# Optimization experiments

Measured on AMD Instinct MI355X. Metric: run time of the kernel, lower is better.

## Reference

```python
"""One inference step (DEPTH layers) of a hybrid decoder with Hymba-style parallel head groups.

Each layer:
  adaLN modulation from c: (shift, scale, gate) for the mixing and the channel sub-layer
  mixing sub-layer (sandwich norm): RMSNorm -> modulate -> ONE combined input projection whose columns
    are partitioned into [q | k | v | gMLP u | gMLP v]; head group A = sliding-window GQA (window 128) with
    learned per-head sinks and a shared T5 relative-position bias, in banded 128-blocks; head group B =
    chunked causal gMLP spatial gating (chunks of 128, per-head 128x128 lower-triangular W_s);
    per-group RMSNorm, concat, ONE output projection -> RMSNorm -> gated residual add
  channel sub-layer (sandwich norm): RMSNorm -> modulate -> squared-ReLU MLP -> RMSNorm -> gated residual add

Inputs: x_prompt (BATCH, SEQ, D_MODEL), x_sample (DEC_BATCH, DEC_SEQ, D_MODEL),
  cache_k / cache_v (DEPTH, DEC_BATCH, min(WINDOW, PAST_LEN), N_KV_HEADS, HEAD_DIM): last window rows of
  the sliding-window attention, chronological (oldest first), positions PAST_LEN-W .. PAST_LEN-1,
  c_prompt (BATCH, D_MODEL), c_sample (DEC_BATCH, D_MODEL), then the weights.
Output tuple:
  y_prompt (BATCH, SEQ, D_MODEL)
  y_sample (DEC_BATCH, DEC_SEQ, D_MODEL)
  new_k_prompt, new_v_prompt (DEPTH, BATCH, min(WINDOW, SEQ), N_KV_HEADS, HEAD_DIM)   window buffer left by the prompt
  new_k_sample, new_v_sample (DEPTH, DEC_BATCH, DEC_SEQ, N_KV_HEADS, HEAD_DIM)      rows appended by the sample tokens
  gmlp_v_sample (DEPTH, DEC_BATCH, DEC_SEQ, GMLP_HEADS, GMLP_HEAD_DIM)             normalised v rows of the new open chunk
"""
import math, functools
import jax, jax.numpy as jnp
from jax import lax


D_MODEL = 2048
BATCH = 4
SEQ = 2048
DEPTH = 1
DEC_BATCH = 128
DEC_SEQ = 4
PAST_LEN = 8192

HEAD_DIM = 64
ATTN_WIDTH = D_MODEL // 2
N_HEADS = ATTN_WIDTH // HEAD_DIM
N_KV_HEADS = max(1, N_HEADS // 8)
GROUP = N_HEADS // N_KV_HEADS
WINDOW = 128
BLOCK = 128
GMLP_WIDTH = D_MODEL - ATTN_WIDTH
GMLP_HEADS = 8
GMLP_HEAD_DIM = GMLP_WIDTH // GMLP_HEADS
CHUNK = 128
D_FF = 4 * D_MODEL
NUM_BUCKETS = 32
MAX_DISTANCE = 128
EPS = 1e-6

Q_COLS = N_HEADS * HEAD_DIM
KV_COLS = N_KV_HEADS * HEAD_DIM
IN_COLS = Q_COLS + 2 * KV_COLS + 2 * GMLP_WIDTH
SPLITS = (Q_COLS, Q_COLS + KV_COLS, Q_COLS + 2 * KV_COLS, Q_COLS + 2 * KV_COLS + GMLP_WIDTH)


def rmsnorm(x, gain):
    x32 = x.astype(jnp.float32)
    y = x32 * lax.rsqrt(jnp.mean(x32 * x32, axis=-1, keepdims=True) + EPS)
    return (y * gain.astype(jnp.float32)).astype(x.dtype)


def adaln_params(c, w_ada, b_ada):
    mod = jax.nn.silu(c) @ w_ada + b_ada
    return jnp.split(mod[:, None, :], 6, axis=-1)


def t5_bucket(dist):
    n = jnp.maximum(dist, 0)
    max_exact = NUM_BUCKETS // 2
    nf = jnp.maximum(n, 1).astype(jnp.float32)
    large = max_exact + (jnp.log(nf / max_exact) / math.log(MAX_DISTANCE / max_exact)
                         * (NUM_BUCKETS - max_exact)).astype(jnp.int32)
    large = jnp.minimum(large, NUM_BUCKETS - 1)
    return jnp.where(n < max_exact, n, large)


def rel_bias(dist, rel_table):
    b = rel_table[t5_bucket(dist)].astype(jnp.float32)
    b = jnp.transpose(b, (2, 0, 1))
    return b.reshape(N_KV_HEADS, GROUP, dist.shape[0], dist.shape[1])


def sink_attend(q, k, v, bias, valid, sinks):
    scale = HEAD_DIM ** -0.5
    logits = jnp.einsum('...qkgd,...jkd->...kgqj', q, k).astype(jnp.float32) * scale + bias
    logits = jnp.where(valid, logits, -1e30)
    sink = sinks.astype(jnp.float32).reshape(N_KV_HEADS, GROUP)[:, :, None, None]
    m = jnp.maximum(jnp.max(logits, axis=-1, keepdims=True), sink)
    p = jnp.exp(logits - m)
    probs = p / (jnp.sum(p, axis=-1, keepdims=True) + jnp.exp(sink - m))
    return jnp.einsum('...kgqj,...jkd->...qkgd', probs.astype(v.dtype), v)


def attention_prompt(q, k, v, rel_table, sinks):
    B, S = q.shape[:2]
    nb = S // BLOCK
    qb = q.reshape(B, nb, BLOCK, N_KV_HEADS, GROUP, HEAD_DIM)
    pad = ((0, 0), (BLOCK, 0), (0, 0), (0, 0))
    k_prev = jnp.pad(k, pad)[:, :S].reshape(B, nb, BLOCK, N_KV_HEADS, HEAD_DIM)
    v_prev = jnp.pad(v, pad)[:, :S].reshape(B, nb, BLOCK, N_KV_HEADS, HEAD_DIM)
    kb = jnp.concatenate([k_prev, k.reshape(B, nb, BLOCK, N_KV_HEADS, HEAD_DIM)], axis=2)
    vb = jnp.concatenate([v_prev, v.reshape(B, nb, BLOCK, N_KV_HEADS, HEAD_DIM)], axis=2)
    qi = jnp.arange(BLOCK)[:, None]
    kj = jnp.arange(2 * BLOCK)[None, :]
    dist = BLOCK + qi - kj
    key_pos = jnp.arange(nb)[:, None, None] * BLOCK - BLOCK + kj[None]
    valid = (dist >= 0) & (dist < WINDOW) & (key_pos >= 0)
    out = sink_attend(qb, kb, vb, rel_bias(dist, rel_table), valid[:, None, None], sinks)
    return out.reshape(B, S, ATTN_WIDTH)


def attention_sample(q, k, v, cache_k, cache_v, rel_table, sinks):
    DB, T = q.shape[:2]
    W = cache_k.shape[1]
    kk = jnp.concatenate([cache_k, k], axis=1)
    vv = jnp.concatenate([cache_v, v], axis=1)
    dist = W + jnp.arange(T)[:, None] - jnp.arange(W + T)[None, :]
    valid = (dist >= 0) & (dist < WINDOW)
    out = sink_attend(q, kk, vv, rel_bias(dist, rel_table), valid, sinks)
    return out.reshape(DB, T, ATTN_WIDTH)


def gmlp_spatial_gate(u, v, w_s, b_s, v_gain):
    B, S, _ = u.shape
    L = min(S, CHUNK)
    n = S // L
    u = u.reshape(B, n, L, GMLP_HEADS, GMLP_HEAD_DIM)
    v = rmsnorm(v.reshape(B, n, L, GMLP_HEADS, GMLP_HEAD_DIM), v_gain)
    w = jnp.tril(w_s[:, :L, :L])
    mixed = jnp.einsum('hij,bnjhc->bnihc', w, v) + jnp.transpose(b_s[:, :L])[None, None, :, :, None]
    out = (u * mixed).reshape(B, S, GMLP_WIDTH)
    return out, v.reshape(B, S, GMLP_HEADS, GMLP_HEAD_DIM)


def trunk_layer(x, c, attend, w_ada, b_ada, g_pre_mix, w_in, gmlp_v_gain, gmlp_w_s, gmlp_b_s,
                g_attn_out, g_gmlp_out, w_out, g_post_mix, g_pre_ff, w_ff1, w_ff2, g_post_ff):
    B, S, _ = x.shape
    sh_m, sc_m, gt_m, sh_f, sc_f, gt_f = adaln_params(c, w_ada, b_ada)
    h = rmsnorm(x, g_pre_mix) * (1 + sc_m) + sh_m
    q, k, v, gu, gv = jnp.split(h @ w_in, SPLITS, axis=-1)
    q = q.reshape(B, S, N_KV_HEADS, GROUP, HEAD_DIM)
    k = k.reshape(B, S, N_KV_HEADS, HEAD_DIM)
    v = v.reshape(B, S, N_KV_HEADS, HEAD_DIM)
    attn_out = attend(q, k, v)
    gmlp_out, v_rows = gmlp_spatial_gate(jax.nn.gelu(gu), jax.nn.gelu(gv), gmlp_w_s, gmlp_b_s, gmlp_v_gain)
    merged = jnp.concatenate([rmsnorm(attn_out, g_attn_out), rmsnorm(gmlp_out, g_gmlp_out)], axis=-1)
    x = x + gt_m * rmsnorm(merged @ w_out, g_post_mix)
    h = rmsnorm(x, g_pre_ff) * (1 + sc_f) + sh_f
    f = jnp.square(jax.nn.relu(h @ w_ff1)) @ w_ff2
    x = x + gt_f * rmsnorm(f, g_post_ff)
    return x, k, v, v_rows


def setup_inputs(seed: int = 0) -> dict:
    key = jax.random.key(seed)
    ks = jax.random.split(key, 24)
    f32 = jnp.float32

    def nrm(k, shape, scale):
        return jax.random.normal(k, shape, f32) * scale

    cw = min(WINDOW, PAST_LEN)
    d_s = D_MODEL ** -0.5
    return {
        'x_prompt': nrm(ks[0], (BATCH, SEQ, D_MODEL), 1.0),
        'x_sample': nrm(ks[1], (DEC_BATCH, DEC_SEQ, D_MODEL), 1.0),
        'cache_k': nrm(ks[2], (DEPTH, DEC_BATCH, cw, N_KV_HEADS, HEAD_DIM), 1.0),
        'cache_v': nrm(ks[3], (DEPTH, DEC_BATCH, cw, N_KV_HEADS, HEAD_DIM), 1.0),
        'c_prompt': nrm(ks[4], (BATCH, D_MODEL), 1.0),
        'c_sample': nrm(ks[5], (DEC_BATCH, D_MODEL), 1.0),
        'rel_bias_table': nrm(ks[6], (NUM_BUCKETS, N_HEADS), 0.5),
        'w_ada': nrm(ks[7], (DEPTH, D_MODEL, 6 * D_MODEL), 0.5 * d_s),
        'b_ada': nrm(ks[8], (DEPTH, 6 * D_MODEL), 0.02),
        'g_pre_mix': 1.0 + nrm(ks[9], (DEPTH, D_MODEL), 0.05),
        'w_in': nrm(ks[10], (DEPTH, D_MODEL, IN_COLS), d_s),
        'attn_sinks': nrm(ks[11], (DEPTH, N_HEADS), 1.0),
        'gmlp_v_gain': 1.0 + nrm(ks[12], (DEPTH, GMLP_HEADS, GMLP_HEAD_DIM), 0.05),
        'gmlp_w_s': nrm(ks[13], (DEPTH, GMLP_HEADS, CHUNK, CHUNK), CHUNK ** -0.5),
        'gmlp_b_s': 1.0 + nrm(ks[14], (DEPTH, GMLP_HEADS, CHUNK), 0.05),
        'g_attn_out': 1.0 + nrm(ks[15], (DEPTH, ATTN_WIDTH), 0.05),
        'g_gmlp_out': 1.0 + nrm(ks[16], (DEPTH, GMLP_WIDTH), 0.05),
        'w_out': nrm(ks[17], (DEPTH, D_MODEL, D_MODEL), d_s),
        'g_post_mix': 1.0 + nrm(ks[18], (DEPTH, D_MODEL), 0.05),
        'g_pre_ff': 1.0 + nrm(ks[19], (DEPTH, D_MODEL), 0.05),
        'w_ff1': nrm(ks[20], (DEPTH, D_MODEL, D_FF), d_s),
        'w_ff2': nrm(ks[21], (DEPTH, D_FF, D_MODEL), D_FF ** -0.5),
        'g_post_ff': 1.0 + nrm(ks[22], (DEPTH, D_MODEL), 0.05),
    }


def reference(x_prompt, x_sample, cache_k, cache_v, c_prompt, c_sample, rel_bias_table, w_ada, b_ada,
              g_pre_mix, w_in, attn_sinks, gmlp_v_gain, gmlp_w_s, gmlp_b_s, g_attn_out, g_gmlp_out,
              w_out, g_post_mix, g_pre_ff, w_ff1, w_ff2, g_post_ff):
    y_p, y_s = x_prompt, x_sample
    kp_rows, vp_rows, ks_rows, vs_rows, gv_rows = [], [], [], [], []
    cw_prompt = min(WINDOW, x_prompt.shape[1])
    for l in range(DEPTH):
        weights = (w_ada[l], b_ada[l], g_pre_mix[l], w_in[l], gmlp_v_gain[l], gmlp_w_s[l], gmlp_b_s[l],
                   g_attn_out[l], g_gmlp_out[l], w_out[l], g_post_mix[l], g_pre_ff[l], w_ff1[l], w_ff2[l],
                   g_post_ff[l])
        attend_p = functools.partial(attention_prompt, rel_table=rel_bias_table, sinks=attn_sinks[l])
        attend_s = functools.partial(attention_sample, cache_k=cache_k[l], cache_v=cache_v[l],
                                     rel_table=rel_bias_table, sinks=attn_sinks[l])
        y_p, k_p, v_p, _ = trunk_layer(y_p, c_prompt, attend_p, *weights)
        y_s, k_s, v_s, gv_s = trunk_layer(y_s, c_sample, attend_s, *weights)
        kp_rows.append(k_p[:, k_p.shape[1] - cw_prompt:])
        vp_rows.append(v_p[:, v_p.shape[1] - cw_prompt:])
        ks_rows.append(k_s)
        vs_rows.append(v_s)
        gv_rows.append(gv_s)
    new_k_prompt = jnp.stack(kp_rows, axis=0)
    new_v_prompt = jnp.stack(vp_rows, axis=0)
    new_k_sample = jnp.stack(ks_rows, axis=0)
    new_v_sample = jnp.stack(vs_rows, axis=0)
    gmlp_v_sample = jnp.stack(gv_rows, axis=0)
    return (y_p, y_s, new_k_prompt, new_v_prompt, new_k_sample, new_v_sample, gmlp_v_sample)
```

## Files before the change

kernel.hip:

```cpp
#include <hip/hip_runtime.h>
#include <hip/hip_cooperative_groups.h>
#include <cstdio>
#include <cstdint>
#include <cmath>
namespace cg = cooperative_groups;

#ifndef MK_N_LAUNCHES
#define MK_N_LAUNCHES 1
#endif
#ifndef MK_CG_SYNC
#define MK_CG_SYNC 0
#endif

namespace pg8 {
#define PG8_LAS __attribute__((address_space(3)))
typedef unsigned short bf16_t;
typedef short bf16x8 __attribute__((ext_vector_type(8)));
typedef float f32x4 __attribute__((ext_vector_type(4)));
typedef unsigned u32x4 __attribute__((ext_vector_type(4)));
typedef unsigned u32x2 __attribute__((ext_vector_type(2)));
constexpr int BM = 256, BK = 64, HALF = 128, HTB = HALF * BK * 2, STAGE_BYTES = 8 * HTB, NXCD = 8, WGM = 8;

__host__ __device__ __forceinline__ int lds_byte(int r, int c) { const int st = (r >> 4) * 2 + (c >> 5), rr = r & 15, cc = c & 31, ob = rr * 64 + cc * 2; return st * 1024 + (ob ^ (((ob >> 9) & 1) << 5)); }
__host__ __device__ __forceinline__ void stage_rc(int b, int& R, int& C) { const int st = b / 1024, sb = b % 1024, swz = sb ^ (((sb >> 9) & 1) << 5); R = (st >> 1) * 16 + swz / 64; C = (st & 1) * 32 + (swz % 64) / 2; }
__host__ __device__ __forceinline__ int perm32(int rho) { const int n = rho >> 4, i = rho & 15; return 8 * (i >> 2) + 4 * n + (i & 3); }

struct Unit { int pm, pn; };
struct Gemm { const bf16_t* A; const bf16_t* Bt; int M, N, K; };

struct StaticOrder {
    int nM, nN, nwg, G, c;
    __host__ __device__ void init(int M, int N, int G_, int c_) { nM = M / BM; nN = N / BM; nwg = nM * nN; G = G_; c = c_; }
    __host__ __device__ bool next(int i, Unit& u) const {
        const long L = (long)i * G + c; if (L >= nwg) return false;
        int wgid = (int)L; { const int q = nwg / NXCD, r = nwg % NXCD, xcd = wgid % NXCD, off = wgid / NXCD; wgid = (xcd < r ? xcd * (q + 1) : r * (q + 1) + (xcd - r) * q) + off; }
        const int nig = WGM * nN, gid = wgid / nig, fm = gid * WGM, gsz = (nM - fm) < WGM ? (nM - fm) : WGM;
        u.pm = fm + ((wgid % nig) % gsz); u.pn = (wgid % nig) / gsz; return true;
    }
    __device__ __forceinline__ void a_ready(const Unit&) const {}
    __device__ __forceinline__ void done(const Unit&) const {}
};

__device__ __forceinline__ unsigned cvt_pk_bf16(float lo, float hi) { unsigned r; asm volatile("v_cvt_pk_bf16_f32 %0, %1, %2" : "=v"(r) : "v"(lo), "v"(hi)); return r; }

__device__ __forceinline__ float gelu_tanh(float x) {
    const float u = x * (0.7978845608028654f + 0.035677408136300125f * x * x);
    const float e = __builtin_amdgcn_exp2f(-2.885390081777927f * u);
    return x * __builtin_amdgcn_rcpf(1.0f + e);
}

constexpr int OY = 0, OKP = 17825792, OVP = 17891328, OKS = 17956864, OVS = 18022400, OGV = 18087936, OUT_TOTAL = 18612224;
constexpr float QSCALE = 0.125f * 1.4426950408889634f;
// ... 54 lines not shown
        for (int ai = 0; ai < 2; ++ai)
#pragma unroll
            for (int m = 0; m < 4; ++m) { bf16_t* rowp = O + (size_t)(row0 + ai * HALF + m * 16) * ldc + col0;
#pragma unroll
                for (int bj = 0; bj < 2; ++bj) { f32x4 v0 = acc[ai][bj][m][0], v1 = acc[ai][bj][m][1];
#pragma unroll
                    for (int e = 0; e < 4; ++e) { const float a = fmaxf(v0[e], 0.f), b = fmaxf(v1[e], 0.f); v0[e] = a * a; v1[e] = b * b; }
                    u32x4 w; w.x = cvt_pk_bf16(v0[0], v0[1]); w.y = cvt_pk_bf16(v0[2], v0[3]); w.z = cvt_pk_bf16(v1[0], v1[1]); w.w = cvt_pk_bf16(v1[2], v1[3]);
                    *(u32x4*)(rowp + bj * HALF) = w; } }
    }
};

template <bool SCALE> struct EpiF32Ssq {
    static constexpr bool PERM = false, AFTER_DRAIN = false, MID = SCALE;
    float* O; float* ssq; const float* ssqm; PG8_LAS float* xr;
    __device__ __forceinline__ void unit_start(const Unit& u, int ui, int tid) const {
        if (SCALE) { if (tid < 256) { const float* p = ssqm + (size_t)(u.pm * BM + tid) * 24; float sa = 0.f, sg = 0.f;
#pragma unroll
                for (int i = 0; i < 4; ++i) { const f32x4 v = *(const f32x4*)(p + 4 * i); sa += (v[0] + v[1]) + (v[2] + v[3]); }
#pragma unroll
                for (int i = 4; i < 6; ++i) { const f32x4 v = *(const f32x4*)(p + 4 * i); sg += (v[0] + v[1]) + (v[2] + v[3]); }
                const float ra = 1.0f / sqrtf(sa * (1.0f / 1024.0f) + 1e-6f), rg = 1.0f / sqrtf(sg * (1.0f / 1024.0f) + 1e-6f);
                xr[(ui & 1) * 512 + tid] = ra / rg; xr[(ui & 1) * 512 + 256 + tid] = rg; } }
    }
    __device__ __forceinline__ void mid(f32x4 (&acc)[2][2][4][2], int ui, int wr, int fr) const {
        if (SCALE) {
#pragma unroll
            for (int ai = 0; ai < 2; ++ai)
#pragma unroll
                for (int m = 0; m < 4; ++m) { const float r = xr[(ui & 1) * 512 + ai * HALF + wr * 64 + m * 16 + fr];
#pragma unroll
                    for (int bj = 0; bj < 2; ++bj)
#pragma unroll
                        for (int n = 0; n < 2; ++n) acc[ai][bj][m][n] = acc[ai][bj][m][n] * r; } }
    }
    __device__ __forceinline__ void operator()(const f32x4 (&acc)[2][2][4][2], const Unit& u, int wr, int wc, int fr, int fq, int ui) const {
        const int col0 = u.pn * BM + wc * 32 + 4 * fq;
#pragma unroll
        for (int ai = 0; ai < 2; ++ai)
#pragma unroll
            for (int m = 0; m < 4; ++m) { const int rl = ai * HALF + wr * 64 + m * 16 + fr, row = u.pm * BM + rl;
                const float rg = SCALE ? xr[(ui & 1) * 512 + 256 + rl] : 1.0f; float s = 0.f;
#pragma unroll
                for (int bj = 0; bj < 2; ++bj)
#pragma unroll
                    for (int n = 0; n < 2; ++n) { const f32x4 v = acc[ai][bj][m][n] * rg; s += (v[0] * v[0] + v[1] * v[1]) + (v[2] * v[2] + v[3] * v[3]);
                        *(f32x4*)(O + (size_t)row * 2048 + col0 + bj * HALF + n * 16) = v; }
                s += __shfl_xor(s, 16); s += __shfl_xor(s, 32);
                if (fq == 0) ssq[(size_t)row * 32 + u.pn * 4 + wc] = s; }
    }
};

template <class Epi, class Sched, bool ALIGN_EPI = false, bool SP2 = false>
__device__ __forceinline__ void gemm_phase(PG8_LAS unsigned char* lds, const Gemm g, const Sched& S, const Epi& E) {
    const int tid = threadIdx.x, wid = __builtin_amdgcn_readfirstlane(tid >> 6), lane = tid & 63, wr = wid >> 2, wc = wid & 3, fr = lane & 15, fq = lane >> 4;
    const int K = g.K, nt = K / BK;
    unsigned voffA[2], voffB[2];
#pragma unroll
    for (int i = 0; i < 2; ++i) { int R, C; stage_rc(tid * 16 + i * 8192, R, C); const int Rb = Epi::PERM ? ((R & ~31) + perm32(R & 31)) : R;
        voffA[i] = (unsigned)(R * K + C) * 2u; voffB[i] = (unsigned)(Rb * K + C) * 2u; }
    const size_t kstep = (size_t)(BK * 2);
    const size_t hstep = (size_t)HALF * K * 2;
    const size_t tstep = 2 * hstep;
    const unsigned ldsw = (unsigned)wid * 1024u;
    const int aoff = lds_byte(wr * 64 + fr, fq * 8), boff = lds_byte(wc * 32 + fr, fq * 8);
#define PG8_SA(b, h) (((b) * 2 + (h)) * HTB)
#define PG8_SB(b, h) ((4 + (b) * 2 + (h)) * HTB)
#define PG8_STAGE(bufoff, gbase, voff) do { _Pragma("unroll") for (int _i = 0; _i < 2; ++_i) \
        __builtin_amdgcn_global_load_lds((const unsigned*)((const char*)(gbase) + (voff)[_i]), (PG8_LAS unsigned*)(lds + (bufoff) + ldsw + _i * 8192), 16, 0, 0); } while (0)
#define PG8_LDA(dst, b, h) do { _Pragma("unroll") for (int m = 0; m < 4; ++m) _Pragma("unroll") for (int k = 0; k < 2; ++k) dst[m][k] = *(const PG8_LAS bf16x8*)(lds + PG8_SA(b, h) + aoff + m * 2048 + k * 1024); } while (0)
#define PG8_LDB(dst, b, h) do { _Pragma("unroll") for (int n = 0; n < 2; ++n) _Pragma("unroll") for (int k = 0; k < 2; ++k) dst[n][k] = *(const PG8_LAS bf16x8*)(lds + PG8_SB(b, h) + boff + n * 2048 + k * 1024); } while (0)
// ... 3 lines not shown
#define PG8_WAIT_L(n) asm volatile("s_waitcnt lgkmcnt(" #n ")" ::: "memory")
#define PG8_BAR __builtin_amdgcn_s_barrier()
#define PG8_SCHED __builtin_amdgcn_sched_barrier(0)
    Unit cur, nxt; int ui = 0;
    if (!S.next(0, cur)) return;
    f32x4 acc[2][2][4][2];
#pragma unroll
    for (int a = 0; a < 2; ++a)
#pragma unroll
        for (int b = 0; b < 2; ++b)
#pragma unroll
            for (int m = 0; m < 4; ++m)
#pragma unroll
                for (int n = 0; n < 2; ++n) acc[a][b][m][n] = (f32x4){0.f, 0.f, 0.f, 0.f};
    bf16x8 At[4][2], B0[2][2], B1[2][2];
    const char* cA = (const char*)g.A + (size_t)cur.pm * tstep; const char* cB = (const char*)g.Bt + (size_t)cur.pn * tstep;
    S.a_ready(cur);
    if constexpr (SP2) {
        PG8_STAGE(PG8_SB(0, 0), cB, voffB); PG8_STAGE(PG8_SB(0, 1), cB + hstep, voffB); PG8_STAGE(PG8_SA(0, 0), cA, voffA); PG8_STAGE(PG8_SA(0, 1), cA + hstep, voffA);
        if (wr == 1) PG8_BAR;
        PG8_WAIT_V(2); PG8_BAR;
        PG8_STAGE(PG8_SB(1, 0), cB + kstep, voffB); PG8_STAGE(PG8_SA(1, 0), cA + kstep, voffA); PG8_STAGE(PG8_SB(1, 1), cB + hstep + kstep, voffB);
        PG8_WAIT_V(6); PG8_BAR;
    } else {
        PG8_STAGE(PG8_SB(0, 0), cB, voffB); PG8_STAGE(PG8_SA(0, 0), cA, voffA); PG8_STAGE(PG8_SB(0, 1), cB + hstep, voffB); PG8_STAGE(PG8_SA(0, 1), cA + hstep, voffA);
        if (wr == 1) PG8_BAR;
        PG8_WAIT_V(4); PG8_BAR;
        PG8_STAGE(PG8_SB(1, 0), cB + kstep, voffB); PG8_STAGE(PG8_SA(1, 0), cA + kstep, voffA); PG8_STAGE(PG8_SB(1, 1), cB + hstep + kstep, voffB);
        PG8_WAIT_V(6); PG8_BAR;
    }
    for (;;) {
        const bool has_next = S.next(ui + 1, nxt);
        const char* nA = has_next ? (const char*)g.A + (size_t)nxt.pm * tstep : cA; const char* nB = has_next ? (const char*)g.Bt + (size_t)nxt.pn * tstep : cB;
        if constexpr (Epi::MID) E.unit_start(cur, ui, tid);
        for (int t = 0; t < nt; t += 2) {
            const bool last = (t == nt - 2);
            const char* a1 = cA + (size_t)(t + 1) * kstep;
            const char* a2 = last ? nA : cA + (size_t)(t + 2) * kstep; const char* b2 = last ? nB : cB + (size_t)(t + 2) * kstep;
            const char* a3 = a2 + kstep; const char* b3 = b2 + kstep;
            if (last && has_next) S.a_ready(nxt);
            if constexpr (Epi::MID) { if (t == (nt >> 1)) E.mid(acc, ui, wr, fr); }
            if constexpr (SP2) {
            PG8_LDB(B0, 0, 0); PG8_LDB(B1, 0, 1); PG8_SCHED; PG8_LDA(At, 0, 0); PG8_STAGE(PG8_SA(1, 1), a1 + hstep, voffA);
            PG8_WAIT_V(8); PG8_WAIT_L(0); PG8_BAR; PG8_MMA(0, 0, At, B0); PG8_MMA(0, 1, At, B1); PG8_BAR; PG8_SCHED;
            PG8_LDA(At, 0, 1); PG8_STAGE(PG8_SB(0, 0), b2, voffB); PG8_STAGE(PG8_SB(0, 1), b2 + hstep, voffB); PG8_STAGE(PG8_SA(0, 0), a2, voffA);
            PG8_WAIT_V(8); PG8_WAIT_L(0); PG8_BAR; PG8_MMA(1, 0, At, B0); PG8_MMA(1, 1, At, B1); PG8_BAR; PG8_SCHED;
            PG8_LDB(B0, 1, 0); PG8_LDB(B1, 1, 1); PG8_SCHED; PG8_LDA(At, 1, 0); PG8_STAGE(PG8_SA(0, 1), a2 + hstep, voffA);
            PG8_WAIT_V(8); PG8_WAIT_L(0); PG8_BAR; PG8_MMA(0, 0, At, B0); PG8_MMA(0, 1, At, B1); PG8_BAR; PG8_SCHED;
            PG8_LDA(At, 1, 1); PG8_STAGE(PG8_SB(1, 0), b3, voffB); PG8_STAGE(PG8_SB(1, 1), b3 + hstep, voffB); PG8_STAGE(PG8_SA(1, 0), a3, voffA);
            PG8_WAIT_V(8); PG8_WAIT_L(0); PG8_BAR; PG8_MMA(1, 0, At, B0); PG8_MMA(1, 1, At, B1); PG8_BAR; PG8_SCHED;
            } else {
            PG8_LDB(B0, 0, 0); PG8_SCHED; PG8_LDA(At, 0, 0); PG8_STAGE(PG8_SA(1, 1), a1 + hstep, voffA);
            PG8_WAIT_L(8); PG8_BAR; PG8_WAIT_L(0); PG8_MMA(0, 0, At, B0); PG8_BAR; PG8_SCHED;
            PG8_LDB(B1, 0, 1); PG8_STAGE(PG8_SB(0, 0), b2, voffB);
            PG8_BAR; PG8_WAIT_L(0); PG8_MMA(0, 1, At, B1); PG8_BAR;
            PG8_LDA(At, 0, 1); PG8_STAGE(PG8_SA(0, 0), a2, voffA);
// ... 36 lines not shown
#undef PG8_WAIT_V
#undef PG8_WAIT_L
#undef PG8_BAR
#undef PG8_SCHED
}
}

constexpr int NWAVES = 8;
constexpr int DM = 2048, MP = 8192, MS = 512, M = MP + MS, INC = 3328, DFF = 8192, NMOD = 12288;
constexpr float EPS = 1e-6f, LOG2E = 1.4426950408889634f;
constexpr int N_PHASES = 9;
constexpr int N_LAUNCHES = MK_N_LAUNCHES;

constexpr size_t MiB = 1u << 20;
constexpr size_t WS_CTL = 0, CTL_ZERO_BYTES = 1 * MiB;
constexpr size_t WS_WIN = 2 * MiB, WS_WOUT = 16 * MiB, WS_WFF1 = 24 * MiB, WS_WFF2 = 56 * MiB;
constexpr size_t WS_MOD = 88 * MiB;
constexpr size_t WS_SSQM = 95 * MiB, WS_SSQO = 96 * MiB, WS_SSQF = 98 * MiB;
constexpr size_t WS_H = 100 * MiB;
constexpr size_t WS_Q = 134 * MiB, WS_K = 151 * MiB, WS_V = 154 * MiB, WS_GU = 157 * MiB, WS_GV = 174 * MiB;
constexpr size_t WS_MG = 191 * MiB;
constexpr size_t WS_O = 225 * MiB;
constexpr size_t WS_F1 = 134 * MiB;
constexpr size_t WS_F = 293 * MiB;
constexpr size_t WS_END = 361 * MiB;
static_assert(WS_SSQM + (size_t)M * 24 * 4 <= WS_SSQO && WS_SSQO + (size_t)M * 32 * 4 <= WS_SSQF && WS_SSQF + (size_t)M * 32 * 4 <= WS_H, "partials");
static_assert(WS_MOD + (size_t)132 * NMOD * 4 <= WS_SSQM && WS_H + (size_t)M * DM * 2 <= WS_Q && WS_Q + (size_t)M * 1024 * 2 <= WS_K && WS_K + (size_t)M * 128 * 2 <= WS_V &&
              WS_V + (size_t)M * 128 * 2 <= WS_GU && WS_GU + (size_t)M * 1024 * 2 <= WS_GV && WS_GV + (size_t)M * 1024 * 2 <= WS_MG && WS_MG + (size_t)M * DM * 2 <= WS_O &&
              WS_O + (size_t)M * DM * 4 <= WS_F && WS_F1 + (size_t)M * DFF * 2 <= WS_F && WS_F + (size_t)M * DM * 4 <= WS_END, "d_ws map");
static_assert(WS_WIN + (size_t)INC * DM * 2 <= WS_WOUT && WS_WOUT + (size_t)DM * DM * 2 <= WS_WFF1 && WS_WFF1 + (size_t)DFF * DM * 2 <= WS_WFF2 && WS_WFF2 + (size_t)DFF * DM * 2 <= WS_MOD, "weights");
constexpr int CW_BAR = 4096;

constexpr int RING_BYTES = 131072;
constexpr int X_RATIO = 131072;
constexpr int X_BKT = X_RATIO + 4096;
constexpr int X_TAB = X_BKT + 512;
constexpr int X_PTR = X_TAB + 2048;
constexpr int X_MISC = 139264;
constexpr int LDS_BYTES = 147456;

#define GAS __attribute__((address_space(1)))
#define LAS __attribute__((address_space(3)))
typedef unsigned short bf16;
typedef unsigned v4u __attribute__((ext_vector_type(4)));
typedef unsigned v2u __attribute__((ext_vector_type(2)));
// ... 162 lines not shown
    for (int m = gw; m < M; m += NGW) {
        const f32x4* xr = (const f32x4*)x_row(xp, xs, m) + lane;
        const float* mr = mod + (size_t)mod_row(m) * NMOD;
        f32x4 v[8]; float s = 0.f;
#pragma unroll
        for (int j = 0; j < 8; ++j) { v[j] = xr[64 * j]; s += (v[j][0] * v[j][0] + v[j][1] * v[j][1]) + (v[j][2] * v[j][2] + v[j][3] * v[j][3]); }
        const float rstd = 1.0f / sqrtf(wave_sum(s) * (1.0f / DM) + EPS);
        v2u* o8 = (v2u*)(H + (size_t)m * DM) + lane;
#pragma unroll
        for (int j = 0; j < 8; ++j) { const int k = 4 * (lane + 64 * j);
            const f32x4 gg = *(const f32x4*)(gpre + k), sh = *(const f32x4*)(mr + k), sc = *(const f32x4*)(mr + DM + k);
            const f32x4 h = v[j] * rstd * gg * (sc + 1.0f) + sh;
            o8[64 * j] = (v2u){cvtpk(h[0], h[1]), cvtpk(h[2], h[3])}; }
    }
}
__device__ __forceinline__ void p5_rows(int gw, int NGW, int lane, const float* xp, const float* xs, const float* mod, const float* O, const float* ssqo,
                                        const float* gpost, const float* gpreff, float* out, bf16* H) {
    for (int m = gw; m < M; m += NGW) {
        const f32x4* xr = (const f32x4*)x_row(xp, xs, m) + lane;
        const f32x4* orow = (const f32x4*)(O + (size_t)m * DM) + lane;
        const float* mr = mod + (size_t)mod_row(m) * NMOD;
        const float so = wave_sum(lane < 32 ? ssqo[(size_t)m * 32 + lane] : 0.f);
        const float rstdo = 1.0f / sqrtf(so * (1.0f / DM) + EPS);
        f32x4 v[8]; float s = 0.f;
#pragma unroll
        for (int j = 0; j < 8; ++j) { const int k = 4 * (lane + 64 * j);
            const f32x4 gt = *(const f32x4*)(mr + 2 * DM + k), gp = *(const f32x4*)(gpost + k);
            v[j] = xr[64 * j] + gt * (orow[64 * j] * rstdo * gp);
            s += (v[j][0] * v[j][0] + v[j][1] * v[j][1]) + (v[j][2] * v[j][2] + v[j][3] * v[j][3]); }
        const float rstd = 1.0f / sqrtf(wave_sum(s) * (1.0f / DM) + EPS);
        f32x4* xo = (f32x4*)(out + (size_t)m * DM) + lane;
        v2u* o8 = (v2u*)(H + (size_t)m * DM) + lane;
#pragma unroll
        for (int j = 0; j < 8; ++j) { const int k = 4 * (lane + 64 * j);
            xo[64 * j] = v[j];
            const f32x4 gg = *(const f32x4*)(gpreff + k), sh = *(const f32x4*)(mr + 3 * DM + k), sc = *(const f32x4*)(mr + 4 * DM + k);
            const f32x4 h = v[j] * rstd * gg * (sc + 1.0f) + sh;
            o8[64 * j] = (v2u){cvtpk(h[0], h[1]), cvtpk(h[2], h[3])}; }
    }
}
__device__ __forceinline__ void p8_rows(int gw, int NGW, int lane, const float* mod, const float* F, const float* ssqf, const float* gpostff, float* out) {
    for (int m = gw; m < M; m += NGW) {
        const f32x4* frow = (const f32x4*)(F + (size_t)m * DM) + lane;
        f32x4* xo = (f32x4*)(out + (size_t)m * DM) + lane;
        const float* mr = mod + (size_t)mod_row(m) * NMOD;
        const float sf = wave_sum(lane < 32 ? ssqf[(size_t)m * 32 + lane] : 0.f);
        const float rstdf = 1.0f / sqrtf(sf * (1.0f / DM) + EPS);
#pragma unroll
        for (int j = 0; j < 8; ++j) { const int k = 4 * (lane + 64 * j);
            const f32x4 gt = *(const f32x4*)(mr + 5 * DM + k), gp = *(const f32x4*)(gpostff + k);
            xo[64 * j] = xo[64 * j] + gt * (frow[64 * j] * rstdf * gp); }
    }
}

constexpr int AT_K = 0, AT_V = 36864, AT_LUT = 70656;
__device__ __forceinline__ void attn_prompt_unit(LAS unsigned char* lds, int b, int nb, int h, const bf16* Qb, const bf16* Kb, const bf16* Vb, bf16* MG, float* ssqm,
                                                 const float* sinks, int tid, int wid, int lane) {
    const int kvh = h >> 3, tokq = b * 2048 + nb * 128, tokk = tokq - 128;
    const LAS int* bkt = (const LAS int*)(lds + X_BKT); const LAS float* tab = (const LAS float*)(lds + X_TAB);
    __syncthreads();
#pragma unroll
    for (int i = 0; i < 4; ++i) { const int idx = tid + 512 * i, key = idx >> 3, ch = idx & 7;
        v4u v = (v4u){0u, 0u, 0u, 0u}; if (nb > 0 || key >= 128) v = *(const v4u*)(Kb + (size_t)(tokk + key) * 128 + kvh * 64 + ch * 8);
        *(LAS v4u*)(lds + AT_K + key * 144 + ch * 16) = v; }
#pragma unroll
    for (int i = 0; i < 4; ++i) { const int idx = tid + 512 * i, key = idx & 255, ch = idx >> 8;
// ... 219 lines not shown
        adaln_phase(lds, vcu, G, tid, wid, lane, INP(4), INP(5), INP(7), INP(8), mod);
        LAS float* scr = (LAS float*)(lds + wid * 16384);
        constexpr int I_IN = (DM / 64) * (INC / 32), I_OUT = (DM / 64) * (DM / 32), I_F1 = (DM / 64) * (DFF / 32), I_F2 = (DFF / 64) * (DM / 32);
        constexpr int NITEMS = I_IN + I_OUT + I_F1 + I_F2;
        for (int it = gw; it < NITEMS; it += NGW) {
            int r = it;
            if (r < I_IN) { p0_transpose_item(INP(10), DM, INC, Win_t, nullptr, scr, r, lane); continue; } r -= I_IN;
            if (r < I_OUT) { const int kb = r / (DM / 32); p0_transpose_item(INP(17), DM, DM, Wout_t, kb < 16 ? INP(15) : INP(16) - 1024, scr, r, lane); continue; } r -= I_OUT;
            if (r < I_F1) { p0_transpose_item(INP(20), DM, DFF, Wff1_t, nullptr, scr, r, lane); continue; } r -= I_F1;
            p0_transpose_item(INP(21), DFF, DM, Wff2_t, nullptr, scr, r, lane);
        }
        if (BOTH(0)) GRID_BAR(0);
    }
    if (IN(1)) { p1_rows(gw, NGW, lane, INP(0), INP(1), mod, INP(9), H); if (BOTH(1)) GRID_BAR(1); }
    if (IN(2)) {
        pg8::Gemm g{H, Win_t, M, INC, DM}; pg8::StaticOrder S; S.init(M, INC, G, bx);
        pg8::EpiInProj E{Qb, Kb, Vb, GU, GV, out};
        pg8::gemm_phase<pg8::EpiInProj, pg8::StaticOrder, true, true>(lds, g, S, E);
        if (BOTH(2)) GRID_BAR(2);
    }
    if (IN(3)) {
        constexpr int N_AP = 1024, N_GP = 512, N_SA = 128, N_SG = 128;
        for (int r = vcu; r < N_AP; r += G) attn_prompt_unit(lds, r >> 8, (r >> 4) & 15, r & 15, Qb, Kb, Vb, MG, ssqm, INP(11), tid, wid, lane);
        for (int r = vcu; r < N_GP; r += G) gmlp_prompt_unit(lds, r >> 7, (r >> 3) & 15, r & 7, GU, GV, INP(13), INP(14), INP(12), MG, ssqm, tid, wid, lane);
        for (int r = vcu; r < N_SA; r += G) attn_sample_unit(lds, r, Qb, Kb, Vb, INP(2), INP(3), MG, ssqm, INP(11), tid, wid, lane);
        for (int r = (vcu + G - (G >> 1)) % G; r < N_SG; r += G) { const int wu = r * 8 + wid; gmlp_sample_wave(wu >> 3, wu & 7, GU, GV, INP(13), INP(14), INP(12), MG, ssqm, out, lane); }
        __syncthreads();
        if (BOTH(3)) GRID_BAR(3);
    }
    if (IN(4)) {
        pg8::Gemm g{MG, Wout_t, M, DM, DM}; pg8::StaticOrder S; S.init(M, DM, G, bx);
        pg8::EpiF32Ssq<true> E{Ob, ssqo, ssqm, (LAS float*)(lds + X_RATIO)};
        pg8::gemm_phase<pg8::EpiF32Ssq<true>, pg8::StaticOrder, true, true>(lds, g, S, E);
        if (BOTH(4)) GRID_BAR(4);
    }
    if (IN(5)) { p5_rows(gw, NGW, lane, INP(0), INP(1), mod, Ob, ssqo, INP(18), INP(19), out, H); if (BOTH(5)) GRID_BAR(5); }
    if (IN(6)) {
        pg8::Gemm g{H, Wff1_t, M, DFF, DM}; pg8::StaticOrder S; S.init(M, DFF, G, bx);
        pg8::EpiRelu2 E{F1, DFF};
        pg8::gemm_phase<pg8::EpiRelu2, pg8::StaticOrder, true, true>(lds, g, S, E);
        if (BOTH(6)) GRID_BAR(6);
    }
    if (IN(7)) {
        pg8::Gemm g{F1, Wff2_t, M, DM, DFF}; pg8::StaticOrder S; S.init(M, DM, G, bx);
        pg8::EpiF32Ssq<false> E{Fb, ssqf, nullptr, (LAS float*)(lds + X_RATIO)};
        pg8::gemm_phase<pg8::EpiF32Ssq<false>, pg8::StaticOrder, true, true>(lds, g, S, E);
        if (BOTH(7)) GRID_BAR(7);
    }
    if (IN(8)) { p8_rows(gw, NGW, lane, mod, Fb, ssqf, INP(22), out); }
#undef IN
#undef BOTH
}

extern "C" void kernel_launch(void* const* d_in, const int* in_sizes, int n_in, void* d_out, int out_size, void* d_ws, size_t ws_size, hipStream_t stream) {
    static int grid = 0;
    if (grid == 0) {
        if (n_in != 23 || out_size != pg8::OUT_TOTAL || ws_size < WS_END) { fprintf(stderr, "kernel_launch: unexpected shapes: n_in %d out %d ws %zu (need >= %zu)\n", n_in, out_size, ws_size, (size_t)WS_END); grid = -1; return; }
        int dev = 0, cus = 0, per_cu = 0;
        if (hipGetDevice(&dev) != hipSuccess || hipDeviceGetAttribute(&cus, hipDeviceAttributeMultiprocessorCount, dev) != hipSuccess) { grid = -1; return; }
        if (hipFuncSetAttribute((const void*)mk_fwd, hipFuncAttributeMaxDynamicSharedMemorySize, LDS_BYTES) != hipSuccess) { fprintf(stderr, "kernel_launch: hipFuncSetAttribute failed\n"); grid = -1; return; }
        if (hipOccupancyMaxActiveBlocksPerMultiprocessor(&per_cu, (const void*)mk_fwd, NWAVES * 64, LDS_BYTES) != hipSuccess || per_cu < 1) { fprintf(stderr, "kernel_launch: occupancy query says %d\n", per_cu); (void)hipGetLastError(); grid = -1; return; }
        grid = cus;
    }
    if (grid < 0) return;
// ... 15 lines not shown
```

Before: 1.168 ms.

## Split-K the tail M-tiles of the output and FF2 GEMMs across CUs

Adds a SplitOrder scheduler for the out-projection and FF2 GEMMs. The first 256 tiles (prompt rows) run full-K as before, while the remaining 16 row tiles (sample rows plus the leftover) are split into 16 K-slices that write fp32 partials to a workspace slab. The row-wise post-norm phases then sum the slices and recompute the squared norm for those rows. This is meant to fix the wave-quantization tail when 272 tiles are spread over the CU grid, at the cost of extra slab traffic, a serial reduction in the row phases, and a reshuffled workspace map. The mid-K rescale in the out-projection is replaced for split units by applying a per-slice scale (ra or rg) depending on which half of K the slice covers.

Measured after the change: 1.101 ms. -5.7%, faster.

```diff
diff --git a/kernel.hip b/kernel.hip
--- a/kernel.hip
+++ b/kernel.hip
@@ -25,17 +25,31 @@
 __host__ __device__ __forceinline__ void stage_rc(int b, int& R, int& C) { const int st = b / 1024, sb = b % 1024, swz = sb ^ (((sb >> 9) & 1) << 5); R = (st >> 1) * 16 + swz / 64; C = (st & 1) * 32 + (swz % 64) / 2; }
 __host__ __device__ __forceinline__ int perm32(int rho) { const int n = rho >> 4, i = rho & 15; return 8 * (i >> 2) + 4 * n + (i & 3); }
 
-struct Unit { int pm, pn; };
+struct Unit { int pm, pn, kt0, nkt, slice; };
 struct Gemm { const bf16_t* A; const bf16_t* Bt; int M, N, K; };
 
 struct StaticOrder {
-    int nM, nN, nwg, G, c;
-    __host__ __device__ void init(int M, int N, int G_, int c_) { nM = M / BM; nN = N / BM; nwg = nM * nN; G = G_; c = c_; }
-    __host__ __device__ bool next(int i, Unit& u) const {
-        const long L = (long)i * G + c; if (L >= nwg) return false;
-        int wgid = (int)L; { const int q = nwg / NXCD, r = nwg % NXCD, xcd = wgid % NXCD, off = wgid / NXCD; wgid = (xcd < r ? xcd * (q + 1) : r * (q + 1) + (xcd - r) * q) + off; }
+    int nM, nN, nwg, G, c, ntf;
+    __host__ __device__ __forceinline__ void init(int M, int N, int K, int G_, int c_) { nM = M / BM; nN = N / BM; nwg = nM * nN; G = G_; c = c_; ntf = K / BK; }
+    __host__ __device__ __forceinline__ void unit_of(int L, Unit& u) const {
+        int wgid = L; { const int q = nwg / NXCD, r = nwg % NXCD, xcd = wgid % NXCD, off = wgid / NXCD; wgid = (xcd < r ? xcd * (q + 1) : r * (q + 1) + (xcd - r) * q) + off; }
         const int nig = WGM * nN, gid = wgid / nig, fm = gid * WGM, gsz = (nM - fm) < WGM ? (nM - fm) : WGM;
-        u.pm = fm + ((wgid % nig) % gsz); u.pn = (wgid % nig) / gsz; return true;
+        u.pm = fm + ((wgid % nig) % gsz); u.pn = (wgid % nig) / gsz; u.kt0 = 0; u.nkt = ntf; u.slice = -1;
+    }
+    __host__ __device__ __forceinline__ bool next(int i, Unit& u) const { const long L = (long)i * G + c; if (L >= nwg) return false; unit_of((int)L, u); return true; }
+    __device__ __forceinline__ void a_ready(const Unit&) const {}
+    __device__ __forceinline__ void done(const Unit&) const {}
+};
+constexpr int NSL = 16;
+struct SplitOrder {
+    StaticOrder full; int G, c, ntf;
+    __host__ __device__ __forceinline__ void init(int K, int G_, int c_) { full.init(8192, 2048, K, G_, c_); G = G_; c = c_; ntf = K / BK; }
+    __host__ __device__ __forceinline__ bool next(int i, Unit& u) const {
+        const long L = (long)i * G + c; if (L >= 512) return false;
+        const bool isfull = L < 256;
+        Unit f; full.unit_of(isfull ? (int)L : 0, f);
+        const int j = (int)L - 256, tile = j / NSL, sl = j % NSL, nsk = ntf / NSL;
+        u.pm = isfull ? f.pm : 32 + (tile >> 3); u.pn = isfull ? f.pn : (tile & 7); u.nkt = isfull ? ntf : nsk; u.kt0 = isfull ? 0 : sl * nsk; u.slice = isfull ? -1 : sl; return true;
     }
     __device__ __forceinline__ void a_ready(const Unit&) const {}
     __device__ __forceinline__ void done(const Unit&) const {}
@@ -120,6 +134,7 @@
 template <bool SCALE> struct EpiF32Ssq {
     static constexpr bool PERM = false, AFTER_DRAIN = false, MID = SCALE;
     float* O; float* ssq; const float* ssqm; PG8_LAS float* xr;
+    float* slab;
     __device__ __forceinline__ void unit_start(const Unit& u, int ui, int tid) const {
         if (SCALE) { if (tid < 256) { const float* p = ssqm + (size_t)(u.pm * BM + tid) * 24; float sa = 0.f, sg = 0.f;
 #pragma unroll
@@ -127,7 +142,7 @@
 #pragma unroll
                 for (int i = 4; i < 6; ++i) { const f32x4 v = *(const f32x4*)(p + 4 * i); sg += (v[0] + v[1]) + (v[2] + v[3]); }
                 const float ra = 1.0f / sqrtf(sa * (1.0f / 1024.0f) + 1e-6f), rg = 1.0f / sqrtf(sg * (1.0f / 1024.0f) + 1e-6f);
-                xr[(ui & 1) * 512 + tid] = ra / rg; xr[(ui & 1) * 512 + 256 + tid] = rg; } }
+                xr[(ui & 1) * 512 + tid] = ra / rg; xr[(ui & 1) * 512 + 256 + tid] = (u.slice >= 0 && u.slice < NSL / 2) ? ra : rg; } }
     }
     __device__ __forceinline__ void mid(f32x4 (&acc)[2][2][4][2], int ui, int wr, int fr) const {
         if (SCALE) {
@@ -142,25 +157,28 @@
     }
     __device__ __forceinline__ void operator()(const f32x4 (&acc)[2][2][4][2], const Unit& u, int wr, int wc, int fr, int fq, int ui) const {
         const int col0 = u.pn * BM + wc * 32 + 4 * fq;
+        const bool part = u.slice >= 0;
+        float* base = (part ? slab + ((size_t)u.slice * 512 + (size_t)(u.pm - 32) * BM) * 2048 : O + (size_t)u.pm * BM * 2048) + (size_t)(wr * 64 + fr) * 2048 + col0;
+        float* sq = ssq + (size_t)(u.pm * BM + wr * 64 + fr) * 32 + u.pn * 4 + wc;
 #pragma unroll
         for (int ai = 0; ai < 2; ++ai)
 #pragma unroll
-            for (int m = 0; m < 4; ++m) { const int rl = ai * HALF + wr * 64 + m * 16 + fr, row = u.pm * BM + rl;
+            for (int m = 0; m < 4; ++m) { const int rl = ai * HALF + wr * 64 + m * 16 + fr;
                 const float rg = SCALE ? xr[(ui & 1) * 512 + 256 + rl] : 1.0f; float s = 0.f;
 #pragma unroll
                 for (int bj = 0; bj < 2; ++bj)
 #pragma unroll
                     for (int n = 0; n < 2; ++n) { const f32x4 v = acc[ai][bj][m][n] * rg; s += (v[0] * v[0] + v[1] * v[1]) + (v[2] * v[2] + v[3] * v[3]);
-                        *(f32x4*)(O + (size_t)row * 2048 + col0 + bj * HALF + n * 16) = v; }
+                        *(f32x4*)(base + (size_t)(ai * HALF + m * 16) * 2048 + bj * HALF + n * 16) = v; }
                 s += __shfl_xor(s, 16); s += __shfl_xor(s, 32);
-                if (fq == 0) ssq[(size_t)row * 32 + u.pn * 4 + wc] = s; }
+                if (!part && fq == 0) sq[(ai * HALF + m * 16) * 32] = s; }
     }
 };
 
 template <class Epi, class Sched, bool ALIGN_EPI = false, bool SP2 = false>
 __device__ __forceinline__ void gemm_phase(PG8_LAS unsigned char* lds, const Gemm g, const Sched& S, const Epi& E) {
     const int tid = threadIdx.x, wid = __builtin_amdgcn_readfirstlane(tid >> 6), lane = tid & 63, wr = wid >> 2, wc = wid & 3, fr = lane & 15, fq = lane >> 4;
-    const int K = g.K, nt = K / BK;
+    const int K = g.K;
     unsigned voffA[2], voffB[2];
 #pragma unroll
     for (int i = 0; i < 2; ++i) { int R, C; stage_rc(tid * 16 + i * 8192, R, C); const int Rb = Epi::PERM ? ((R & ~31) + perm32(R & 31)) : R;
@@ -194,7 +212,7 @@
 #pragma unroll
                 for (int n = 0; n < 2; ++n) acc[a][b][m][n] = (f32x4){0.f, 0.f, 0.f, 0.f};
     bf16x8 At[4][2], B0[2][2], B1[2][2];
-    const char* cA = (const char*)g.A + (size_t)cur.pm * tstep; const char* cB = (const char*)g.Bt + (size_t)cur.pn * tstep;
+    const char* cA = (const char*)g.A + (size_t)cur.pm * tstep + (size_t)cur.kt0 * kstep; const char* cB = (const char*)g.Bt + (size_t)cur.pn * tstep + (size_t)cur.kt0 * kstep;
     S.a_ready(cur);
     if constexpr (SP2) {
         PG8_STAGE(PG8_SB(0, 0), cB, voffB); PG8_STAGE(PG8_SB(0, 1), cB + hstep, voffB); PG8_STAGE(PG8_SA(0, 0), cA, voffA); PG8_STAGE(PG8_SA(0, 1), cA + hstep, voffA);
@@ -211,7 +229,8 @@
     }
     for (;;) {
         const bool has_next = S.next(ui + 1, nxt);
-        const char* nA = has_next ? (const char*)g.A + (size_t)nxt.pm * tstep : cA; const char* nB = has_next ? (const char*)g.Bt + (size_t)nxt.pn * tstep : cB;
+        const char* nA = has_next ? (const char*)g.A + (size_t)nxt.pm * tstep + (size_t)nxt.kt0 * kstep : cA; const char* nB = has_next ? (const char*)g.Bt + (size_t)nxt.pn * tstep + (size_t)nxt.kt0 * kstep : cB;
+        const int nt = cur.nkt;
         if constexpr (Epi::MID) E.unit_start(cur, ui, tid);
         for (int t = 0; t < nt; t += 2) {
             const bool last = (t == nt - 2);
@@ -219,7 +238,7 @@
             const char* a2 = last ? nA : cA + (size_t)(t + 2) * kstep; const char* b2 = last ? nB : cB + (size_t)(t + 2) * kstep;
             const char* a3 = a2 + kstep; const char* b3 = b2 + kstep;
             if (last && has_next) S.a_ready(nxt);
-            if constexpr (Epi::MID) { if (t == (nt >> 1)) E.mid(acc, ui, wr, fr); }
+            if constexpr (Epi::MID) { if (cur.slice < 0 && t == (nt >> 1)) E.mid(acc, ui, wr, fr); }
             if constexpr (SP2) {
             PG8_LDB(B0, 0, 0); PG8_LDB(B1, 0, 1); PG8_SCHED; PG8_LDA(At, 0, 0); PG8_STAGE(PG8_SA(1, 1), a1 + hstep, voffA);
             PG8_WAIT_V(8); PG8_WAIT_L(0); PG8_BAR; PG8_MMA(0, 0, At, B0); PG8_MMA(0, 1, At, B1); PG8_BAR; PG8_SCHED;
@@ -286,21 +305,25 @@
 
 constexpr size_t MiB = 1u << 20;
 constexpr size_t WS_CTL = 0, CTL_ZERO_BYTES = 1 * MiB;
-constexpr size_t WS_WIN = 2 * MiB, WS_WOUT = 16 * MiB, WS_WFF1 = 24 * MiB, WS_WFF2 = 56 * MiB;
-constexpr size_t WS_MOD = 88 * MiB;
-constexpr size_t WS_SSQM = 95 * MiB, WS_SSQO = 96 * MiB, WS_SSQF = 98 * MiB;
-constexpr size_t WS_H = 100 * MiB;
+constexpr size_t WS_WIN = 2 * MiB, WS_WOUT = 16 * MiB, WS_WFF1 = 24 * MiB, WS_WFF2 = 90 * MiB;
+constexpr size_t WS_H = 56 * MiB;
+constexpr size_t WS_MOD = 122 * MiB;
+constexpr size_t WS_SSQM = 129 * MiB, WS_SSQO = 130 * MiB, WS_SSQF = 132 * MiB;
 constexpr size_t WS_Q = 134 * MiB, WS_K = 151 * MiB, WS_V = 154 * MiB, WS_GU = 157 * MiB, WS_GV = 174 * MiB;
-constexpr size_t WS_MG = 191 * MiB;
-constexpr size_t WS_O = 225 * MiB;
+constexpr size_t WS_MG = 202 * MiB;
+constexpr size_t WS_O = 134 * MiB;
 constexpr size_t WS_F1 = 134 * MiB;
-constexpr size_t WS_F = 293 * MiB;
-constexpr size_t WS_END = 361 * MiB;
-static_assert(WS_SSQM + (size_t)M * 24 * 4 <= WS_SSQO && WS_SSQO + (size_t)M * 32 * 4 <= WS_SSQF && WS_SSQF + (size_t)M * 32 * 4 <= WS_H, "partials");
-static_assert(WS_MOD + (size_t)132 * NMOD * 4 <= WS_SSQM && WS_H + (size_t)M * DM * 2 <= WS_Q && WS_Q + (size_t)M * 1024 * 2 <= WS_K && WS_K + (size_t)M * 128 * 2 <= WS_V &&
-              WS_V + (size_t)M * 128 * 2 <= WS_GU && WS_GU + (size_t)M * 1024 * 2 <= WS_GV && WS_GV + (size_t)M * 1024 * 2 <= WS_MG && WS_MG + (size_t)M * DM * 2 <= WS_O &&
-              WS_O + (size_t)M * DM * 4 <= WS_F && WS_F1 + (size_t)M * DFF * 2 <= WS_F && WS_F + (size_t)M * DM * 4 <= WS_END, "d_ws map");
-static_assert(WS_WIN + (size_t)INC * DM * 2 <= WS_WOUT && WS_WOUT + (size_t)DM * DM * 2 <= WS_WFF1 && WS_WFF1 + (size_t)DFF * DM * 2 <= WS_WFF2 && WS_WFF2 + (size_t)DFF * DM * 2 <= WS_MOD, "weights");
+constexpr size_t WS_F = 270 * MiB;
+constexpr size_t WS_SLAB4 = 270 * MiB;
+constexpr size_t WS_SLAB7 = 2 * MiB;
+constexpr size_t WS_END = 338 * MiB;
+constexpr size_t SLAB_BYTES = (size_t)16 * 512 * 2048 * 4;
+static_assert(WS_SSQM + (size_t)M * 24 * 4 <= WS_SSQO && WS_SSQO + (size_t)M * 32 * 4 <= WS_SSQF && WS_SSQF + (size_t)M * 32 * 4 <= WS_Q, "partials");
+static_assert(WS_MOD + (size_t)132 * NMOD * 4 <= WS_SSQM && WS_H + (size_t)M * DM * 2 <= WS_WFF2 && WS_Q + (size_t)M * 1024 * 2 <= WS_K && WS_K + (size_t)M * 128 * 2 <= WS_V &&
+              WS_V + (size_t)M * 128 * 2 <= WS_GU && WS_GU + (size_t)M * 1024 * 2 <= WS_GV && WS_GV + (size_t)M * 1024 * 2 <= WS_MG && WS_O + (size_t)M * DM * 4 <= WS_MG &&
+              WS_MG + (size_t)M * DM * 2 <= WS_F && WS_F1 + (size_t)M * DFF * 2 <= WS_F && WS_F + (size_t)M * DM * 4 <= WS_END && WS_SLAB4 + SLAB_BYTES <= WS_END &&
+              WS_SLAB7 + SLAB_BYTES <= WS_WFF2, "d_ws map");
+static_assert(WS_WIN + (size_t)INC * DM * 2 <= WS_WOUT && WS_WOUT + (size_t)DM * DM * 2 <= WS_WFF1 && WS_WFF1 + (size_t)DFF * DM * 2 <= WS_H && WS_WFF2 + (size_t)DFF * DM * 2 <= WS_MOD, "weights");
 constexpr int CW_BAR = 4096;
 
 constexpr int RING_BYTES = 131072;
@@ -493,19 +516,37 @@
             o8[64 * j] = (v2u){cvtpk(h[0], h[1]), cvtpk(h[2], h[3])}; }
     }
 }
-__device__ __forceinline__ void p5_rows(int gw, int NGW, int lane, const float* xp, const float* xs, const float* mod, const float* O, const float* ssqo,
+__device__ __forceinline__ float gemm_row(int m, int lane, const float* O, const float* ssq, const float* slab, f32x4 (&o)[8]) {
+    float s;
+    if (m < MP) { const f32x4* orow = (const f32x4*)(O + (size_t)m * DM) + lane;
+#pragma unroll
+        for (int j = 0; j < 8; ++j) o[j] = orow[64 * j];
+        s = lane < 32 ? ssq[(size_t)m * 32 + lane] : 0.f;
+    } else { const f32x4* srow = (const f32x4*)(slab + (size_t)(m - MP) * DM) + lane;
+#pragma unroll
+        for (int j = 0; j < 8; ++j) o[j] = srow[64 * j];
+#pragma unroll 1
+        for (int sl = 1; sl < pg8::NSL; ++sl) { const f32x4* p = srow + (size_t)sl * (512 * DM / 4);
+#pragma unroll
+            for (int j = 0; j < 8; ++j) o[j] = o[j] + p[64 * j]; }
+        s = 0.f;
+#pragma unroll
+        for (int j = 0; j < 8; ++j) s += (o[j][0] * o[j][0] + o[j][1] * o[j][1]) + (o[j][2] * o[j][2] + o[j][3] * o[j][3]);
+    }
+    return wave_sum(s);
+}
+__device__ __forceinline__ void p5_rows(int gw, int NGW, int lane, const float* xp, const float* xs, const float* mod, const float* O, const float* ssqo, const float* slab,
                                         const float* gpost, const float* gpreff, float* out, bf16* H) {
     for (int m = gw; m < M; m += NGW) {
         const f32x4* xr = (const f32x4*)x_row(xp, xs, m) + lane;
-        const f32x4* orow = (const f32x4*)(O + (size_t)m * DM) + lane;
         const float* mr = mod + (size_t)mod_row(m) * NMOD;
-        const float so = wave_sum(lane < 32 ? ssqo[(size_t)m * 32 + lane] : 0.f);
-        const float rstdo = 1.0f / sqrtf(so * (1.0f / DM) + EPS);
-        f32x4 v[8]; float s = 0.f;
+        f32x4 v[8];
+        const float rstdo = 1.0f / sqrtf(gemm_row(m, lane, O, ssqo, slab, v) * (1.0f / DM) + EPS);
+        float s = 0.f;
 #pragma unroll
         for (int j = 0; j < 8; ++j) { const int k = 4 * (lane + 64 * j);
             const f32x4 gt = *(const f32x4*)(mr + 2 * DM + k), gp = *(const f32x4*)(gpost + k);
-            v[j] = xr[64 * j] + gt * (orow[64 * j] * rstdo * gp);
+            v[j] = xr[64 * j] + gt * (v[j] * rstdo * gp);
             s += (v[j][0] * v[j][0] + v[j][1] * v[j][1]) + (v[j][2] * v[j][2] + v[j][3] * v[j][3]); }
         const float rstd = 1.0f / sqrtf(wave_sum(s) * (1.0f / DM) + EPS);
         f32x4* xo = (f32x4*)(out + (size_t)m * DM) + lane;
@@ -518,17 +559,16 @@
             o8[64 * j] = (v2u){cvtpk(h[0], h[1]), cvtpk(h[2], h[3])}; }
     }
 }
-__device__ __forceinline__ void p8_rows(int gw, int NGW, int lane, const float* mod, const float* F, const float* ssqf, const float* gpostff, float* out) {
+__device__ __forceinline__ void p8_rows(int gw, int NGW, int lane, const float* mod, const float* F, const float* ssqf, const float* slab, const float* gpostff, float* out) {
     for (int m = gw; m < M; m += NGW) {
-        const f32x4* frow = (const f32x4*)(F + (size_t)m * DM) + lane;
         f32x4* xo = (f32x4*)(out + (size_t)m * DM) + lane;
         const float* mr = mod + (size_t)mod_row(m) * NMOD;
-        const float sf = wave_sum(lane < 32 ? ssqf[(size_t)m * 32 + lane] : 0.f);
-        const float rstdf = 1.0f / sqrtf(sf * (1.0f / DM) + EPS);
+        f32x4 v[8];
+        const float rstdf = 1.0f / sqrtf(gemm_row(m, lane, F, ssqf, slab, v) * (1.0f / DM) + EPS);
 #pragma unroll
         for (int j = 0; j < 8; ++j) { const int k = 4 * (lane + 64 * j);
             const f32x4 gt = *(const f32x4*)(mr + 5 * DM + k), gp = *(const f32x4*)(gpostff + k);
-            xo[64 * j] = xo[64 * j] + gt * (frow[64 * j] * rstdf * gp); }
+            xo[64 * j] = xo[64 * j] + gt * (v[j] * rstdf * gp); }
     }
 }
 
@@ -778,7 +818,7 @@
     }
     if (IN(1)) { p1_rows(gw, NGW, lane, INP(0), INP(1), mod, INP(9), H); if (BOTH(1)) GRID_BAR(1); }
     if (IN(2)) {
-        pg8::Gemm g{H, Win_t, M, INC, DM}; pg8::StaticOrder S; S.init(M, INC, G, bx);
+        pg8::Gemm g{H, Win_t, M, INC, DM}; pg8::StaticOrder S; S.init(M, INC, DM, G, bx);
         pg8::EpiInProj E{Qb, Kb, Vb, GU, GV, out};
         pg8::gemm_phase<pg8::EpiInProj, pg8::StaticOrder, true, true>(lds, g, S, E);
         if (BOTH(2)) GRID_BAR(2);
@@ -793,25 +833,25 @@
         if (BOTH(3)) GRID_BAR(3);
     }
     if (IN(4)) {
-        pg8::Gemm g{MG, Wout_t, M, DM, DM}; pg8::StaticOrder S; S.init(M, DM, G, bx);
-        pg8::EpiF32Ssq<true> E{Ob, ssqo, ssqm, (LAS float*)(lds + X_RATIO)};
-        pg8::gemm_phase<pg8::EpiF32Ssq<true>, pg8::StaticOrder, true, true>(lds, g, S, E);
+        pg8::Gemm g{MG, Wout_t, M, DM, DM}; pg8::SplitOrder S; S.init(DM, G, bx);
+        pg8::EpiF32Ssq<true> E{Ob, ssqo, ssqm, (LAS float*)(lds + X_RATIO), (float*)(ws + WS_SLAB4)};
+        pg8::gemm_phase<pg8::EpiF32Ssq<true>, pg8::SplitOrder, true, true>(lds, g, S, E);
         if (BOTH(4)) GRID_BAR(4);
     }
-    if (IN(5)) { p5_rows(gw, NGW, lane, INP(0), INP(1), mod, Ob, ssqo, INP(18), INP(19), out, H); if (BOTH(5)) GRID_BAR(5); }
+    if (IN(5)) { p5_rows(gw, NGW, lane, INP(0), INP(1), mod, Ob, ssqo, (const float*)(ws + WS_SLAB4), INP(18), INP(19), out, H); if (BOTH(5)) GRID_BAR(5); }
     if (IN(6)) {
-        pg8::Gemm g{H, Wff1_t, M, DFF, DM}; pg8::StaticOrder S; S.init(M, DFF, G, bx);
+        pg8::Gemm g{H, Wff1_t, M, DFF, DM}; pg8::StaticOrder S; S.init(M, DFF, DM, G, bx);
         pg8::EpiRelu2 E{F1, DFF};
         pg8::gemm_phase<pg8::EpiRelu2, pg8::StaticOrder, true, true>(lds, g, S, E);
         if (BOTH(6)) GRID_BAR(6);
     }
     if (IN(7)) {
-        pg8::Gemm g{F1, Wff2_t, M, DM, DFF}; pg8::StaticOrder S; S.init(M, DM, G, bx);
-        pg8::EpiF32Ssq<false> E{Fb, ssqf, nullptr, (LAS float*)(lds + X_RATIO)};
-        pg8::gemm_phase<pg8::EpiF32Ssq<false>, pg8::StaticOrder, true, true>(lds, g, S, E);
+        pg8::Gemm g{F1, Wff2_t, M, DM, DFF}; pg8::SplitOrder S; S.init(DFF, G, bx);
+        pg8::EpiF32Ssq<false> E{Fb, ssqf, nullptr, (LAS float*)(lds + X_RATIO), (float*)(ws + WS_SLAB7)};
+        pg8::gemm_phase<pg8::EpiF32Ssq<false>, pg8::SplitOrder, true, true>(lds, g, S, E);
         if (BOTH(7)) GRID_BAR(7);
     }
-    if (IN(8)) { p8_rows(gw, NGW, lane, mod, Fb, ssqf, INP(22), out); }
+    if (IN(8)) { p8_rows(gw, NGW, lane, mod, Fb, ssqf, (const float*)(ws + WS_SLAB7), INP(22), out); }
 #undef IN
 #undef BOTH
 }
```
